# Performance work log

Measured on AMD Instinct MI355X. Metric: run time of the kernel, lower is better.

## Reference

```python
"""Hybrid decoder layer: parallel gated token mixers (dilated sliding-window attention,
forgetting attention, memory cross-attention) + squared-ReLU MLP.

Inputs:
  x   (BATCH, SEQ, D_MODEL) residual stream
  mem (BATCH, MEM_LEN, D_MODEL) fixed memory tokens
  per-layer parameters stacked on a leading DEPTH axis.
Output: (BATCH, SEQ, D_MODEL) residual stream after DEPTH layers.
"""
import jax, jax.numpy as jnp
from jax import lax

D_MODEL = 1024
BATCH = 8
SEQ = 4096
DEPTH = 1

HEAD_DIM = 64
DIL_GROUPS = ((128, 1), (512, 4), (2048, 16))
N_DIL_GROUPS = 3
DIL_HEADS = 4
DIL_WIDTH = N_DIL_GROUPS * DIL_HEADS * HEAD_DIM
DIL_OUT = DIL_HEADS * HEAD_DIM
FOX_HEADS = 8
FOX_WIDTH = FOX_HEADS * HEAD_DIM
MEM_HEADS = 4
MEM_HEAD_DIM = 128
MEM_WIDTH = MEM_HEADS * MEM_HEAD_DIM
MEM_LEN = 256
ROT_DIM = HEAD_DIM // 4
ROPE_THETA = 500000.0
D_FF = 4 * D_MODEL
N_BRANCH = 3
BLOCK_Q = 128
IN_SPLITS = (DIL_WIDTH, DIL_WIDTH, DIL_WIDTH, FOX_WIDTH, FOX_WIDTH, FOX_WIDTH, FOX_HEADS, MEM_WIDTH)
IN_WIDTH = 3 * DIL_WIDTH + 3 * FOX_WIDTH + FOX_HEADS + MEM_WIDTH
EPS = 1e-6


def rmsnorm(x, g):
    xf = x.astype(jnp.float32)
    y = xf * lax.rsqrt(jnp.mean(xf * xf, axis=-1, keepdims=True) + EPS)
    return (y * g.astype(jnp.float32)).astype(x.dtype)


def partial_rope(x, cos, sin):
    half = ROT_DIM // 2
    c = cos[None, :, None, None, :].astype(x.dtype)
    s = sin[None, :, None, None, :].astype(x.dtype)
    x1 = x[..., :half]
    x2 = x[..., half:ROT_DIM]
    return jnp.concatenate([x1 * c - x2 * s, x2 * c + x1 * s, x[..., ROT_DIM:]], axis=-1)


def banded_causal_attention(q, k, v, n_back):
    """Causal window attention: query n sees keys n-n_back..n. q,k,v: (G, N, H, E).
    Returns out (G, N, H, E) float32 and log-sum-exp (G, N, H) float32."""
    G, N, H, E = q.shape
    C = n_back
    nb = -(-N // C)
    pad = nb * C - N
    padw = ((0, 0), (0, pad), (0, 0), (0, 0))
    qb = jnp.pad(q.astype(jnp.float32), padw).reshape(G, nb, C, H, E)
    kb = jnp.pad(k.astype(jnp.float32), padw).reshape(G, nb, C, H, E)
    vb = jnp.pad(v.astype(jnp.float32), padw).reshape(G, nb, C, H, E)
    k_prev = jnp.concatenate([jnp.zeros_like(kb[:, :1]), kb[:, :-1]], axis=1)
    v_prev = jnp.concatenate([jnp.zeros_like(vb[:, :1]), vb[:, :-1]], axis=1)
    kk = jnp.concatenate([k_prev, kb], axis=2)
    vv = jnp.concatenate([v_prev, vb], axis=2)
    s = jnp.einsum('gbqhe,gbkhe->gbhqk', qb, kk) * (HEAD_DIM ** -0.5)
    qi = jnp.arange(C)[:, None]
    kj = jnp.arange(2 * C)[None, :]
    dist = qi + C - kj
    in_band = (dist >= 0) & (dist <= n_back)
    blk_ok = (jnp.arange(nb)[:, None] > 0) | (jnp.arange(2 * C)[None, :] >= C)
    mask = in_band[None, :, :] & blk_ok[:, None, :]
    s = jnp.where(mask[None, :, None], s, -jnp.inf)
    m = jnp.max(s, axis=-1, keepdims=True)
    p = jnp.exp(s - m)
    den = jnp.sum(p, axis=-1, keepdims=True)
    out = jnp.einsum('gbhqk,gbkhe->gbqhe', p, vv) / den.transpose(0, 1, 3, 2, 4)
    lse = (m + jnp.log(den))[..., 0].transpose(0, 1, 3, 2)
    out = out.reshape(G, nb * C, H, E)[:, :N]
    lse = lse.reshape(G, nb * C, H)[:, :N]
    return out, lse


def dilated_group(q, k, v, window, dilation):
    """Query t attends to t, t-d, t-2d, ..., t-window (strided gather by residue class).
    q,k,v: (B, T, H, E)."""
    B, T, H, E = q.shape
    n = T // dilation

    def to_sub(a):
        return a.reshape(B, n, dilation, H, E).transpose(0, 2, 1, 3, 4).reshape(B * dilation, n, H, E)

    out, lse = banded_causal_attention(to_sub(q), to_sub(k), to_sub(v), window // dilation)
    out = out.reshape(B, dilation, n, H, E).transpose(0, 2, 1, 3, 4).reshape(B, T, H, E)
    lse = lse.reshape(B, dilation, n, H).transpose(0, 2, 1, 3).reshape(B, T, H)
    return out, lse


def fox_attention(q, k, v, logf):
    """Forgetting attention, causal, swept over 128-query blocks.
    q,k,v: (B, T, H, E); logf: (B, T, H) log forget gates. Returns (B, T, H*E) float32."""
    B, T, H, E = q.shape
    nq = T // BLOCK_Q
    kf = k.astype(jnp.float32)
    vf = v.astype(jnp.float32)
    c = jnp.cumsum(logf.astype(jnp.float32), axis=1)
    q_blocks = q.astype(jnp.float32).reshape(B, nq, BLOCK_Q, H, E).transpose(1, 0, 2, 3, 4)
    c_blocks = c.reshape(B, nq, BLOCK_Q, H).transpose(1, 0, 2, 3)
    starts = jnp.arange(nq) * BLOCK_Q
    c_keys = c.transpose(0, 2, 1)
    key_pos = jnp.arange(T)

    def one_block(args):
        qi, ci, start = args
        s = jnp.einsum('bqhe,bkhe->bhqk', qi, kf) * (HEAD_DIM ** -0.5)
        s = s + ci.transpose(0, 2, 1)[..., None] - c_keys[:, :, None, :]
        qpos = start + jnp.arange(BLOCK_Q)
        s = jnp.where(key_pos[None, :] <= qpos[:, None], s, -jnp.inf)
        p = jax.nn.softmax(s, axis=-1)
        return jnp.einsum('bhqk,bkhe->bqhe', p, vf)

    out = lax.map(one_block, (q_blocks, c_blocks, starts))
    return out.transpose(1, 0, 2, 3, 4).reshape(B, T, H * E)


def setup_inputs(seed: int = 0) -> dict:
    key = jax.random.key(seed)
    ks = jax.random.split(key, 24)
    L, D = DEPTH, D_MODEL

    def nrm(k, shape, fan_in):
        return jax.random.normal(k, shape, jnp.float32) * (fan_in ** -0.5)

    def gain(k, shape):
        return 1.0 + 0.05 * jax.random.normal(k, shape, jnp.float32)

    return {
        "x": jax.random.normal(ks[0], (BATCH, SEQ, D), jnp.float32),
        "mem": jax.random.normal(ks[1], (BATCH, MEM_LEN, D), jnp.float32),
        "g_mix": gain(ks[2], (L, D)),
        "w_in": nrm(ks[3], (L, D, IN_WIDTH), D),
        "b_f": 3.0 + 0.1 * jax.random.normal(ks[4], (L, FOX_HEADS), jnp.float32),
        "g_qA": gain(ks[5], (L, HEAD_DIM)),
        "g_kA": gain(ks[6], (L, HEAD_DIM)),
        "g_qB": gain(ks[7], (L, HEAD_DIM)),
        "g_kB": gain(ks[8], (L, HEAD_DIM)),
        "g_mem": gain(ks[9], (L, D)),
        "w_mem_kv": nrm(ks[10], (L, D, 2 * MEM_WIDTH), D),
        "g_qM": gain(ks[11], (L, MEM_HEAD_DIM)),
        "g_kM": gain(ks[12], (L, MEM_HEAD_DIM)),
        "w_gate": nrm(ks[13], (L, D, N_BRANCH * D), D),
        "b_gate": 0.1 * jax.random.normal(ks[14], (L, N_BRANCH * D), jnp.float32),
        "w_br_a": nrm(ks[15], (L, DIL_OUT, D), DIL_OUT),
        "w_br_b": nrm(ks[16], (L, FOX_WIDTH, D), FOX_WIDTH),
        "w_br_m": nrm(ks[17], (L, MEM_WIDTH, D), MEM_WIDTH),
        "w_out": nrm(ks[18], (L, D, D), D),
        "g_mlp": gain(ks[19], (L, D)),
        "w_up": nrm(ks[20], (L, D, D_FF), D),
        "w_down": nrm(ks[21], (L, D_FF, D), D_FF),
    }


def reference(x, mem, g_mix, w_in, b_f, g_qA, g_kA, g_qB, g_kB, g_mem, w_mem_kv, g_qM, g_kM,
              w_gate, b_gate, w_br_a, w_br_b, w_br_m, w_out, g_mlp, w_up, w_down):
    B, T, D = x.shape
    dt = x.dtype
    inv_freq = ROPE_THETA ** (-jnp.arange(0, ROT_DIM, 2, dtype=jnp.float32) / ROT_DIM)
    ang = jnp.arange(T, dtype=jnp.float32)[:, None] * inv_freq[None, :]
    cos, sin = jnp.cos(ang), jnp.sin(ang)
    offs = []
    acc = 0
    for w in IN_SPLITS[:-1]:
        acc += w
        offs.append(acc)

    for l in range(DEPTH):
        h = rmsnorm(x, g_mix[l])
        proj = h @ w_in[l]
        qa, ka, va, qb, kb, vb, fl, qm = jnp.split(proj, offs, axis=-1)

        qa = partial_rope(rmsnorm(qa.reshape(B, T, N_DIL_GROUPS, DIL_HEADS, HEAD_DIM), g_qA[l]), cos, sin)
        ka = partial_rope(rmsnorm(ka.reshape(B, T, N_DIL_GROUPS, DIL_HEADS, HEAD_DIM), g_kA[l]), cos, sin)
        va = va.reshape(B, T, N_DIL_GROUPS, DIL_HEADS, HEAD_DIM)
        outs, lses = [], []
        for gi, (win, dil) in enumerate(DIL_GROUPS):
            o, s = dilated_group(qa[:, :, gi], ka[:, :, gi], va[:, :, gi], win, dil)
            outs.append(o)
            lses.append(s)
        alpha = jax.nn.softmax(jnp.stack(lses, axis=0), axis=0)
        ya = jnp.sum(alpha[..., None] * jnp.stack(outs, axis=0), axis=0).reshape(B, T, DIL_OUT).astype(dt)

        qb = rmsnorm(qb.reshape(B, T, FOX_HEADS, HEAD_DIM), g_qB[l])
        kb = rmsnorm(kb.reshape(B, T, FOX_HEADS, HEAD_DIM), g_kB[l])
        vb = vb.reshape(B, T, FOX_HEADS, HEAD_DIM)
        logf = jax.nn.log_sigmoid(fl.astype(jnp.float32) + b_f[l].astype(jnp.float32))
        yb = fox_attention(qb, kb, vb, logf).astype(dt)

        mem_n = rmsnorm(mem, g_mem[l])
        km, vm = jnp.split(mem_n @ w_mem_kv[l], 2, axis=-1)
        km = rmsnorm(km.reshape(B, MEM_LEN, MEM_HEADS, MEM_HEAD_DIM), g_kM[l]).astype(jnp.float32)
        vm = vm.reshape(B, MEM_LEN, MEM_HEADS, MEM_HEAD_DIM).astype(jnp.float32)
        qm = rmsnorm(qm.reshape(B, T, MEM_HEADS, MEM_HEAD_DIM), g_qM[l]).astype(jnp.float32)
        sm = jnp.einsum('bthe,bshe->bhts', qm, km) * (MEM_HEAD_DIM ** -0.5)
        pm = jax.nn.softmax(sm, axis=-1)
        ym = jnp.einsum('bhts,bshe->bthe', pm, vm).reshape(B, T, MEM_WIDTH).astype(dt)

        gates = jax.nn.sigmoid(h @ w_gate[l] + b_gate[l]).reshape(B, T, N_BRANCH, D)
        merged = (gates[:, :, 0] * (ya @ w_br_a[l])
                  + gates[:, :, 1] * (yb @ w_br_b[l])
                  + gates[:, :, 2] * (ym @ w_br_m[l]))
        x = x + merged @ w_out[l]

        h2 = rmsnorm(x, g_mlp[l])
        x = x + jnp.square(jax.nn.relu(h2 @ w_up[l])) @ w_down[l]
    return x
```

## Files before the change

### kernel.hip

```cpp
#include <hip/hip_runtime.h>
#include <hip/hip_cooperative_groups.h>
#include <cstdio>
#include <cstdint>
namespace cg = cooperative_groups;

#ifndef MK_MULTI
#define MK_MULTI 0
#endif

#define LAS __attribute__((address_space(3)))
typedef unsigned short bf16_t;
typedef short bf16x8 __attribute__((ext_vector_type(8)));
typedef short s16x4 __attribute__((ext_vector_type(4)));
typedef float f32x4 __attribute__((ext_vector_type(4)));
typedef float f32x16 __attribute__((ext_vector_type(16)));
typedef unsigned u32x4 __attribute__((ext_vector_type(4)));
typedef unsigned u32x2 __attribute__((ext_vector_type(2)));

constexpr int B_ = 8, T_ = 4096, DM = 1024, M_ = B_ * T_;
constexpr int NPH = 8;
constexpr float EPS_ = 1e-6f;
constexpr float LOG2E = 1.4426950408889634f, LN2 = 0.6931471805599453f;
constexpr float QSCALE = 0.125f * LOG2E;
constexpr float QSCALE_M = 0.08838834764831845f * LOG2E;

constexpr size_t MiB = 1u << 20;
constexpr size_t WS_SSQ = 0, WS_COS = 256 * 1024, WS_SIN = 384 * 1024, WS_BAR = 512 * 1024, WS_BAR_BYTES = 16384;
constexpr size_t WS_LOGF = 1 * MiB, WS_C2 = 2 * MiB, WS_LSE = 3 * MiB, WS_LO = 4 * MiB + 768 * 1024;
constexpr size_t WS_WCAT = 5 * MiB, WS_WBR = 22 * MiB, WS_WOUT = 25 * MiB, WS_WUP = 27 * MiB, WS_WDN = 35 * MiB;
constexpr size_t WS_KM = 43 * MiB, WS_VM = 45 * MiB;
constexpr size_t WS_QA = 48 * MiB, WS_KA = 96 * MiB, WS_VA = 144 * MiB, WS_QB = 192 * MiB, WS_KB = 224 * MiB, WS_VB = 256 * MiB, WS_QM = 288 * MiB;
constexpr size_t WS_GATES = 320 * MiB, WS_END = 512 * MiB;
constexpr size_t WS_MERGED = 48 * MiB, WS_X1B = 320 * MiB, WS_HMID = 48 * MiB;
constexpr size_t DO_DIL = 0, DO_Y = 48 * MiB;
constexpr int LDS_BYTES = 147456;

struct Params { const float* in[22]; float* out; unsigned char* ws; int ph_lo, ph_hi; };

__device__ __forceinline__ unsigned pk2(float lo, float hi) {
    typedef float f2 __attribute__((ext_vector_type(2))); typedef __bf16 b2 __attribute__((ext_vector_type(2)));
    f2 v = {lo, hi}; b2 b = __builtin_convertvector(v, b2); return __builtin_bit_cast(unsigned, b);
}
__device__ __forceinline__ float bf2f(unsigned short u) { return __uint_as_float(((unsigned)u) << 16); }
__device__ __forceinline__ u32x4 pack8(f32x4 a, f32x4 b) { u32x4 w; w.x = pk2(a[0], a[1]); w.y = pk2(a[2], a[3]); w.z = pk2(b[0], b[1]); w.w = pk2(b[2], b[3]); return w; }
__device__ __forceinline__ void unpack8(u32x4 w, f32x4& a, f32x4& b) {
    a[0] = __uint_as_float(w.x << 16); a[1] = __uint_as_float(w.x & 0xffff0000u); a[2] = __uint_as_float(w.y << 16); a[3] = __uint_as_float(w.y & 0xffff0000u);
    b[0] = __uint_as_float(w.z << 16); b[1] = __uint_as_float(w.z & 0xffff0000u); b[2] = __uint_as_float(w.w << 16); b[3] = __uint_as_float(w.w & 0xffff0000u);
}
__device__ __forceinline__ float sigmoidf_(float x) { return __builtin_amdgcn_rcpf(1.0f + __builtin_amdgcn_exp2f(-x * LOG2E)); }

namespace pg8 {
constexpr int BM = 256, BK = 64, HALF = 128, HTB = HALF * BK * 2, STAGE_BYTES = 8 * HTB, NXCD = 8, WGM = 8;
__host__ __device__ __forceinline__ int lds_byte(int r, int c) { const int st = (r >> 4) * 2 + (c >> 5), rr = r & 15, cc = c & 31, ob = rr * 64 + cc * 2; return st * 1024 + (ob ^ (((ob >> 9) & 1) << 5)); }
__host__ __device__ __forceinline__ void stage_rc(int b, int& R, int& C) { const int st = b / 1024, sb = b % 1024, swz = sb ^ (((sb >> 9) & 1) << 5); R = (st >> 1) * 16 + swz / 64; C = (st & 1) * 32 + (swz % 64) / 2; }
__host__ __device__ __forceinline__ int perm32(int rho) { const int n = rho >> 4, i = rho & 15; return 8 * (i >> 2) + 4 * n + (i & 3); }

struct Unit { int pm, pn, k0, nt, tag, first; };
struct Gemm { const bf16_t* A; const bf16_t* Bt; int lda, ldb; };

__device__ __forceinline__ void tile_order(int L, int nM, int nN, int& pm, int& pn) {
    const int nwg = nM * nN; int wgid = L;
    { const int q = nwg / NXCD, r = nwg % NXCD, xcd = wgid % NXCD, off = wgid / NXCD; wgid = (xcd < r ? xcd * (q + 1) : r * (q + 1) + (xcd - r) * q) + off; }
    const int nig = WGM * nN, gid = wgid / nig, fm = gid * WGM, gsz = (nM - fm) < WGM ? (nM - fm) : WGM;
// ... 63 lines not shown
        E(acc, cur, wr, wc, fr, fq);
        if (!has_next) break;
        if (nxt.first) {
#pragma unroll
            for (int a = 0; a < 2; ++a)
#pragma unroll
                for (int b = 0; b < 2; ++b)
#pragma unroll
                    for (int m = 0; m < 4; ++m)
#pragma unroll
                        for (int n = 0; n < 2; ++n) acc[a][b][m][n] = (f32x4){0.f, 0.f, 0.f, 0.f};
        }
        cur = nxt; cA = nA; cB = nB; ++ui;
        if (wr == 1) PG8_BAR;
    }
    PG8_WAIT_V(0);
    PG8_BAR;
#undef PG8_SA
#undef PG8_SB
#undef PG8_STAGE
#undef PG8_LDA
#undef PG8_LDB
#undef PG8_MMA
#undef PG8_WAIT_V
#undef PG8_WAIT_L
#undef PG8_BAR
#undef PG8_SCHED
}
}

typedef f32x4 Acc[2][2][4][2];

struct EpiP1 {
    bf16_t *QA, *KA, *VA, *QB, *KB, *VB, *QM, *KM, *VM; unsigned char* GATES8;
    const float *g_qA, *g_kA, *g_qB, *g_kB, *b_gate, *cosT, *sinT;

    __device__ __forceinline__ void norm64(Acc& acc, int rowbase, int wc, int fq, const float* gain, float scale, bool rope, bf16_t* base, int hpb, int h, int dl) const {
        const bool dorope = rope && fq < 2;
        const int db0 = dorope ? 4 * fq : 8 * fq, dn = dorope ? 8 : 4;
#pragma unroll
        for (int ai = 0; ai < 2; ++ai)
#pragma unroll
            for (int m = 0; m < 4; ++m) {
                const int mrow = rowbase + ai * 128 + m * 16, b = mrow >> 12, t = mrow & 4095;
                float ss = 0.f;
#pragma unroll
                for (int bj = 0; bj < 2; ++bj)
#pragma unroll
                    for (int n = 0; n < 2; ++n) { const f32x4 x = acc[ai][bj][m][n]; ss += (x[0] * x[0] + x[1] * x[1]) + (x[2] * x[2] + x[3] * x[3]); }
                ss += __shfl_xor(ss, 16); ss += __shfl_xor(ss, 32);
                const float rstd = __builtin_amdgcn_rsqf(ss * (1.0f / 64.0f) + EPS_) * scale;
                f32x4 y[2][2];
#pragma unroll
                for (int n = 0; n < 2; ++n) { y[0][n] = acc[ai][0][m][n] * rstd * *(const f32x4*)(gain + db0 + dn * n); y[1][n] = acc[ai][1][m][n] * rstd * *(const f32x4*)(gain + 32 + 8 * fq + 4 * n); }
                if (dorope) {
                    const f32x4 c4 = *(const f32x4*)(cosT + t * 8 + 4 * fq), s4 = *(const f32x4*)(sinT + t * 8 + 4 * fq);
                    const f32x4 x1 = y[0][0], x2 = y[0][1];
                    y[0][0] = x1 * c4 - x2 * s4; y[0][1] = x2 * c4 + x1 * s4;
                }
                const int r = t & ((1 << dl) - 1), j = t >> dl;
                const int R = ((b * hpb + h) << 12) + (r << (12 - dl)) + j;
                bf16_t* p = base + (size_t)(R >> 6) * 4096 + (R & 63) * 8 + fq * 512;
#pragma unroll
                for (int bj = 0; bj < 2; ++bj) *(u32x4*)(p + bj * 2048) = pack8(y[bj][0], y[bj][1]);
            }
    }
    __device__ __forceinline__ void v64(Acc& acc, int rowbase, int fq, bf16_t* base, int hpb, int h, int dl) const {
#pragma unroll
        for (int ai = 0; ai < 2; ++ai)
#pragma unroll
            for (int m = 0; m < 4; ++m) {
                const int mrow = rowbase + ai * 128 + m * 16, b = mrow >> 12, t = mrow & 4095;
                const int r = t & ((1 << dl) - 1), j = t >> dl;
                const int R = ((b * hpb + h) << 12) + (r << (12 - dl)) + j;
                bf16_t* p = base + (size_t)(R >> 6) * 4096 + (R & 63) * 32 + fq * 8;
#pragma unroll
                for (int bj = 0; bj < 2; ++bj) *(u32x4*)(p + bj * 2048) = pack8(acc[ai][bj][m][0], acc[ai][bj][m][1]);
            }
    }
    __device__ __forceinline__ void raw128(Acc& acc, int rowbase, int wc, int fq, bf16_t* base, int tl, int lg, bool isv) const {
#pragma unroll
        for (int ai = 0; ai < 2; ++ai)
#pragma unroll
            for (int m = 0; m < 4; ++m) {
                const int mrow = rowbase + ai * 128 + m * 16, b = mrow >> lg, t = mrow & ((1 << lg) - 1);
#pragma unroll
                for (int bj = 0; bj < 2; ++bj) {
                    const int R = ((b * 4 + 2 * tl + bj) << lg) + t;
                    bf16_t* p = isv ? base + (size_t)(R >> 6) * 8192 + wc * 2048 + (R & 63) * 32 + fq * 8
                                    : base + (size_t)(R >> 6) * 8192 + (4 * wc + fq) * 512 + (R & 63) * 8;
                    *(u32x4*)p = pack8(acc[ai][bj][m][0], acc[ai][bj][m][1]);
                }
            }
    }
    __device__ __forceinline__ void operator()(Acc& acc, const pg8::Unit& u, int wr, int wc, int fr_in, int fq_in) const {
        int fr = fr_in, fq = fq_in; asm volatile("" : "+v"(fr), "+v"(fq));
        const int pn = u.pn;
        const int rowbase = u.pm * 256 + wr * 64 + fr;
        if (pn < 15) {
            if (pn < 3)       norm64(acc, rowbase, wc, fq, g_qA, QSCALE, true, QA + (size_t)pn * M_ * 256, 4, wc, 2 * pn);
            else if (pn < 6)  norm64(acc, rowbase, wc, fq, g_kA, 1.0f, true, KA + (size_t)(pn - 3) * M_ * 256, 4, wc, 2 * (pn - 3));
            else if (pn < 9)  v64(acc, rowbase, fq, VA + (size_t)(pn - 6) * M_ * 256, 4, wc, 2 * (pn - 6));
            else if (pn < 11) norm64(acc, rowbase, wc, fq, g_qB, QSCALE, false, QB, 8, 4 * (pn - 9) + wc, 0);
            else if (pn < 13) norm64(acc, rowbase, wc, fq, g_kB, 1.0f, false, KB, 8, 4 * (pn - 11) + wc, 0);
            else              v64(acc, rowbase, fq, VB, 8, 4 * (pn - 13) + wc, 0);
        } else if (pn < 17) {
            raw128(acc, rowbase, wc, fq, QM, pn - 15, 12, false);
        } else if (pn < 29) {
            const int colt = (pn - 17) * 256 + wc * 32 + 8 * fq;
            f32x4 bv[2][2];
#pragma unroll
            for (int bj = 0; bj < 2; ++bj)
#pragma unroll
                for (int n = 0; n < 2; ++n) bv[bj][n] = *(const f32x4*)(b_gate + colt + bj * 128 + 4 * n);
            const int lane_ = fr + 16 * fq, wid_ = wr * 4 + wc;
#pragma unroll
            for (int ai = 0; ai < 2; ++ai)
#pragma unroll
                for (int m = 0; m < 4; ++m) {
                    u32x4 w;
#pragma unroll
                    for (int bj = 0; bj < 2; ++bj)
#pragma unroll
                        for (int n = 0; n < 2; ++n) {
                            const f32x4 v = acc[ai][bj][m][n] + bv[bj][n]; unsigned pk = 0;
#pragma unroll
                            for (int e = 0; e < 4; ++e) { unsigned q = (unsigned)(sigmoidf_(v[e]) * 255.0f + 0.5f); q = q < 1u ? 1u : q; pk |= q << (8 * e); }
                            w[bj * 2 + n] = pk;
                        }
                    *(u32x4*)(GATES8 + ((((((size_t)u.pm * 12 + (pn - 17)) * 2 + ai) * 4 + m) * 8 + wid_) * 64 + lane_) * 16) = w;
                }
        } else {
            const int rb = rowbase - M_;
            if (pn < 31) raw128(acc, rb, wc, fq, KM, pn - 29, 8, false);
            else         raw128(acc, rb, wc, fq, VM, pn - 31, 8, true);
        }
    }
};

struct EpiMerge {
    const unsigned char* GATES8; bf16_t* MERGED;
    __device__ __forceinline__ void operator()(Acc& acc, const pg8::Unit& u, int wr, int wc, int fr_in, int fq_in) const {
        int fr = fr_in, fq = fq_in; asm volatile("" : "+v"(fr), "+v"(fq));
        const int rowbase = u.pm * 256 + wr * 64 + fr, col = u.pn * 256 + wc * 32 + 8 * fq, br = u.tag;
        const int lane_ = fr + 16 * fq, wid_ = wr * 4 + wc;
#pragma unroll
        for (int ai = 0; ai < 2; ++ai)
#pragma unroll
            for (int m = 0; m < 4; ++m) {
                const size_t frag = (((size_t)ai * 4 + m) * 8 + wid_) * 64 + lane_;
                const u32x4 gn = *(const u32x4*)(GATES8 + ((((size_t)u.pm * 12 + br * 4 + u.pn) * 8) * 512 + frag) * 16);
                if (br < 2) {
                    const u32x4 gd = *(const u32x4*)(GATES8 + ((((size_t)u.pm * 12 + (br + 1) * 4 + u.pn) * 8) * 512 + frag) * 16);
#pragma unroll
                    for (int bj = 0; bj < 2; ++bj)
#pragma unroll
                        for (int n = 0; n < 2; ++n)
#pragma unroll
                            for (int e = 0; e < 4; ++e)
                                acc[ai][bj][m][n][e] *= (float)((gn[bj * 2 + n] >> (8 * e)) & 0xffu) * __builtin_amdgcn_rcpf((float)((gd[bj * 2 + n] >> (8 * e)) & 0xffu));
                } else {
                    const int row = rowbase + ai * 128 + m * 16;
#pragma unroll
                    for (int bj = 0; bj < 2; ++bj) {
                        f32x4 o[2];
#pragma unroll
                        for (int n = 0; n < 2; ++n)
#pragma unroll
// ... 83 lines not shown
        const int ti = i / 3, br = i - 3 * ti; const int L = ti * G + c; if (L >= 512) return false;
        pg8::tile_order(L, 128, 4, u.pm, u.pn); u.k0 = (br == 0) ? 0 : (br == 1 ? 256 : 768); u.nt = (br == 0) ? 4 : 8; u.tag = br; u.first = (br == 0); return true; } };

__device__ __forceinline__ float max3f(float a, float b, float c) { float r; asm("v_max3_f32 %0, %1, %2, %3" : "=v"(r) : "v"(a), "v"(b), "v"(c)); return r; }
__device__ __forceinline__ float max2f(float a, float b) { float r; asm("v_max_f32_e32 %0, %1, %2" : "=v"(r) : "v"(a), "v"(b)); return r; }
__device__ __forceinline__ float halfmax(float m) { auto rr = __builtin_amdgcn_permlane32_swap(__float_as_uint(m), __float_as_uint(m), false, false); return max2f(__uint_as_float(rr[0]), __uint_as_float(rr[1])); }
__device__ __forceinline__ float halfsum(float m) { auto rr = __builtin_amdgcn_permlane32_swap(__float_as_uint(m), __float_as_uint(m), false, false); return __uint_as_float(rr[0]) + __uint_as_float(rr[1]); }
__device__ __forceinline__ float rowmax32(f32x16& p0, f32x16& p1) {
    asm volatile("s_nop 15\n\ts_nop 7" : "+v"(p0), "+v"(p1));
    float a = max3f(p0[0], p0[1], p1[0]), b = max3f(p0[2], p0[3], p1[1]); a = max3f(a, p1[2], p1[3]);
#pragma unroll
    for (int r = 4; r < 16; r += 4) { a = max3f(a, p0[r], p0[r + 1]); b = max3f(b, p0[r + 2], p0[r + 3]); a = max3f(a, p1[r], p1[r + 1]); b = max3f(b, p1[r + 2], p1[r + 3]); }
    return halfmax(max2f(a, b));
}

template <int D, int MODE>
__device__ __forceinline__ void attn_unit(LAS unsigned char* lds, const bf16_t* __restrict__ Qs, const bf16_t* __restrict__ Ks, const bf16_t* __restrict__ Vs,
                                          const float* __restrict__ c2s, int qblk, bf16_t* out, int opitch, int orow0, int odl, float* lse, int fox_lo, float smax) {
    constexpr int TB = 128 * D, NP = TB / 16 / 512, KS = D / 16, DB = D / 32, TE = 64 * D;
    constexpr int TPS = (D == 64) ? 2 : 1;
    constexpr int OFF_V = 2 * TPS * TB, OFF_C = 4 * TPS * TB, OFF_O = OFF_C + 2 * TPS * 256, PITCH = 2 * D + 16;
    const int tid = threadIdx.x, lane = tid & 63, wid = __builtin_amdgcn_readfirstlane(tid >> 6), r32 = lane & 31, hi = lane >> 5;
    const int jw = qblk * 256 + 32 * wid;
    int kt_lo = 0, kt_hi = 4;
    if (MODE == 0) { kt_lo = 4 * qblk - 2; if (kt_lo < 0) kt_lo = 0; kt_hi = 4 * qblk + 4; }
    if (MODE == 1) { kt_hi = 4 * qblk + 4; kt_lo = fox_lo; }
    const int ntile = kt_hi - kt_lo, nstep = (ntile + TPS - 1) / TPS;
#define KT(i) ((MODE == 1) ? (kt_hi - 1 - (i)) : (kt_lo + (i)))
    bf16x8 qf[KS];
    { const bf16_t* qp = Qs + (size_t)(jw >> 6) * TE + ((jw & 63) + r32) * 8 + hi * 512;
#pragma unroll
      for (int ks = 0; ks < KS; ++ks) qf[ks] = *(const bf16x8*)(qp + ks * 1024); }
    float cq = 0.f; if (MODE == 1) cq = c2s[jw + r32];
    f32x16 o[DB];
#pragma unroll
    for (int d = 0; d < DB; ++d)
#pragma unroll
        for (int i = 0; i < 16; ++i) o[d][i] = 0.f;
    float mrun = (MODE == 1) ? 0.f : -1e30f, lrun = 0.f; bool started = false; (void)started;
    u32x4 kr[TPS][NP], vr[TPS][NP]; f32x4 cr[TPS];
#pragma unroll
    for (int sb = 0; sb < TPS; ++sb) cr[sb] = (f32x4){0.f, 0.f, 0.f, 0.f};
#define ATT_GLOAD(st_) do { _Pragma("unroll") for (int sb_ = 0; sb_ < TPS; ++sb_) { const int i_ = (st_) * TPS + sb_; if (i_ < ntile) { const int kt_ = KT(i_); \
        const u32x4* kp_ = (const u32x4*)(Ks + (size_t)kt_ * TE) + tid; const u32x4* vp_ = (const u32x4*)(Vs + (size_t)kt_ * TE) + tid; \
        _Pragma("unroll") for (int p_ = 0; p_ < NP; ++p_) { kr[sb_][p_] = kp_[p_ * 512]; vr[sb_][p_] = vp_[p_ * 512]; } \
        if (MODE == 1) { if (tid < 16) cr[sb_] = ((const f32x4*)(c2s + kt_ * 64))[tid]; } } } } while (0)
    constexpr int OFF_F = OFF_O + 8 * 32 * PITCH;
    if (MODE == 1) { if (lane == 0) ((LAS unsigned*)(lds + OFF_F))[wid] = 0u; }
    ATT_GLOAD(0);
    for (int st = 0; st < nstep; ++st) {
#pragma unroll
        for (int sb = 0; sb < TPS; ++sb) { const int slot = (st & 1) * TPS + sb;
          LAS u32x4* kd = (LAS u32x4*)(lds + slot * TB) + tid; LAS u32x4* vd = (LAS u32x4*)(lds + OFF_V + slot * TB) + tid;
#pragma unroll
          for (int p = 0; p < NP; ++p) { kd[p * 512] = kr[sb][p]; vd[p * 512] = vr[sb][p]; }
          if (MODE == 1) { if (tid < 16) ((LAS f32x4*)(lds + OFF_C + slot * 256))[tid] = cr[sb]; } }
        __syncthreads();
        if (MODE == 1) {
            const u32x4 f0 = ((const LAS u32x4*)(lds + OFF_F))[0], f1 = ((const LAS u32x4*)(lds + OFF_F))[1];
            if ((f0.x & f0.y & f0.z & f0.w & f1.x & f1.y & f1.z & f1.w) != 0u) break;
        }
        if (st + 1 < nstep) ATT_GLOAD(st + 1);
#pragma unroll
      for (int sb = 0; sb < TPS; ++sb) {
        const int it = st * TPS + sb; if (it >= ntile) break;
        const int kt = KT(it);
        const int buf = (st & 1) * TPS + sb;
        bool active = true;
        if (MODE == 0) active = (kt * 64 + 63 >= jw - 128) && (kt * 64 <= jw + 31);
        if (MODE == 1) {
            active = (kt * 64 <= jw + 31);
            if (active) { const float cend = ((const LAS float*)(lds + OFF_C + buf * 256))[63];
                active = !started || __builtin_amdgcn_ballot_w64(smax + cq - cend - mrun >= -135.0f) != 0;
                if (!active) { if (lane == 0) ((LAS unsigned*)(lds + OFF_F))[wid] = 1u; } }
        }
        if (active) {
            f32x16 s0, s1;
            if (MODE == 1) {
                const LAS f32x4* cb = (const LAS f32x4*)(lds + OFF_C + buf * 256);
                const float cqm = cq - mrun;
#pragma unroll
                for (int i4 = 0; i4 < 4; ++i4) { const f32x4 c0 = cb[2 * i4 + hi], c1 = cb[8 + 2 * i4 + hi];
#pragma unroll
                    for (int e = 0; e < 4; ++e) { s0[4 * i4 + e] = cqm - c0[e]; s1[4 * i4 + e] = cqm - c1[e]; } }
            } else {
#pragma unroll
                for (int i = 0; i < 16; ++i) { s0[i] = 0.f; s1[i] = 0.f; }
            }
            const LAS unsigned char* kb = lds + buf * TB + hi * 1024 + r32 * 16;
#pragma unroll
            for (int ks = 0; ks < KS; ++ks) {
                const bf16x8 a0 = *(const LAS bf16x8*)(kb + ks * 2048), a1 = *(const LAS bf16x8*)(kb + ks * 2048 + 512);
                s0 = __builtin_amdgcn_mfma_f32_32x32x16_bf16(a0, qf[ks], s0, 0, 0, 0);
                s1 = __builtin_amdgcn_mfma_f32_32x32x16_bf16(a1, qf[ks], s1, 0, 0, 0);
            }
            const int q = jw + r32, key0 = kt * 64 + 4 * hi;
            if (MODE == 0) {
#pragma unroll
                for (int i = 0; i < 16; ++i) { const int key = key0 + 8 * (i >> 2) + (i & 3);
                    if (key > q || key < q - 128) s0[i] = -INFINITY;
                    if (key + 32 > q || key + 32 < q - 128) s1[i] = -INFINITY; }
            }
            if (MODE == 1) {
                if (kt * 64 + 63 > jw) {
#pragma unroll
                    for (int i = 0; i < 16; ++i) { const int key = key0 + 8 * (i >> 2) + (i & 3);
                        if (key > q) s0[i] = -INFINITY;
                        if (key + 32 > q) s1[i] = -INFINITY; }
                }
            }
            const float mx = rowmax32(s0, s1);
            float rs = 0.f;
            if (MODE == 1) {
                if (!started) {
                    started = true; mrun = mx;
#pragma unroll
                    for (int i = 0; i < 16; ++i) { s0[i] -= mx; s1[i] -= mx; }
                } else if (__builtin_amdgcn_ballot_w64(mx > 0.f) != 0) {
                    const float dl = max2f(mx, 0.f), alpha = __builtin_amdgcn_exp2f(-dl);
                    mrun += dl; lrun *= alpha;
#pragma unroll
                    for (int i = 0; i < 16; ++i) { s0[i] -= dl; s1[i] -= dl; }
#pragma unroll
                    for (int d = 0; d < DB; ++d)
#pragma unroll
                        for (int i = 0; i < 16; ++i) o[d][i] *= alpha;
                }
// ... 144 lines not shown
            for (int d = 0; d < 2; ++d)
#pragma unroll
                for (int kk = 0; kk < 4; ++kk) {
                    const s16x4 lo = __builtin_bit_cast(s16x4, __builtin_amdgcn_ds_read_tr16_b64_v4i16((LAS v4i16_t*)(vb + d * 4096 + kk * 1024)));
                    const s16x4 hh = __builtin_bit_cast(s16x4, __builtin_amdgcn_ds_read_tr16_b64_v4i16((LAS v4i16_t*)(vb + d * 4096 + kk * 1024 + 512)));
                    const bf16x8 vf = (bf16x8){lo[0], lo[1], lo[2], lo[3], hh[0], hh[1], hh[2], hh[3]};
                    o[d] = __builtin_amdgcn_mfma_f32_32x32x16_bf16(vf, __builtin_bit_cast(bf16x8, pw[kk]), o[d], 0, 0, 0);
                }
        }
        lrun = halfsum(lrun);
        const float inv = 1.0f / lrun;
        if (hi == 0) cur.lse[(size_t)(cur.orow0 + ((jw + r32) << cur.odl)) * 4] = (mrun + __builtin_amdgcn_logf(lrun)) * LN2;
        LAS unsigned char* stw = lds + OFF_O + wid * (32 * PITCH);
#pragma unroll
        for (int d = 0; d < 2; ++d)
#pragma unroll
            for (int i4 = 0; i4 < 4; ++i4) {
                u32x2 w; w.x = pk2(o[d][4 * i4] * inv, o[d][4 * i4 + 1] * inv); w.y = pk2(o[d][4 * i4 + 2] * inv, o[d][4 * i4 + 3] * inv);
                *(LAS u32x2*)(stw + r32 * PITCH + (32 * d + 8 * i4 + 4 * hi) * 2) = w;
            }
#pragma unroll
        for (int it = 0; it < 4; ++it) {
            const int row = it * 8 + (lane >> 3), ch = lane & 7;
            const u32x4 v = *(const LAS u32x4*)(stw + row * PITCH + ch * 16);
            const int mrow = cur.orow0 + ((jw + row) << cur.odl);
            *(u32x4*)(cur.out + (size_t)mrow * 256 + ch * 8) = v;
        }
        __syncthreads();
        cur = nxt;
    }
#undef DIL_LOAD
}

__device__ __forceinline__ void memnorm_unit(LAS unsigned char* lds, bf16_t* tiles, const float* gain, float scale) {
    int tid = threadIdx.x; asm volatile("" : "+v"(tid));
    const int lane = tid & 63, wid = tid >> 6;
    LAS float* part = (LAS float*)lds;
    u32x4 raw[4][2];
#pragma unroll
    for (int t = 0; t < 4; ++t) { raw[t][0] = *(const u32x4*)(tiles + (size_t)t * 8192 + (2 * wid) * 512 + lane * 8); raw[t][1] = *(const u32x4*)(tiles + (size_t)t * 8192 + (2 * wid + 1) * 512 + lane * 8); }
#pragma unroll
    for (int t = 0; t < 4; ++t) {
        f32x4 a0, a1, b0, b1; unpack8(raw[t][0], a0, a1); unpack8(raw[t][1], b0, b1);
        float ss = 0.f;
#pragma unroll
        for (int e = 0; e < 4; ++e) ss += a0[e] * a0[e] + a1[e] * a1[e] + b0[e] * b0[e] + b1[e] * b1[e];
        part[(t * 8 + wid) * 64 + lane] = ss;
    }
    __syncthreads();
    const f32x4 g0 = *(const f32x4*)(gain + 16 * wid), g1 = *(const f32x4*)(gain + 16 * wid + 4), g2 = *(const f32x4*)(gain + 16 * wid + 8), g3 = *(const f32x4*)(gain + 16 * wid + 12);
#pragma unroll
    for (int t = 0; t < 4; ++t) {
        float tot = 0.f;
#pragma unroll
        for (int w = 0; w < 8; ++w) tot += part[(t * 8 + w) * 64 + lane];
        const float rstd = __builtin_amdgcn_rsqf(tot * (1.0f / 128.0f) + EPS_) * scale;
        f32x4 a0, a1, b0, b1; unpack8(raw[t][0], a0, a1); unpack8(raw[t][1], b0, b1);
        *(u32x4*)(tiles + (size_t)t * 8192 + (2 * wid) * 512 + lane * 8) = pack8(a0 * g0 * rstd, a1 * g1 * rstd);
        *(u32x4*)(tiles + (size_t)t * 8192 + (2 * wid + 1) * 512 + lane * 8) = pack8(b0 * g2 * rstd, b1 * g3 * rstd);
    }
    __syncthreads();
}

__device__ __forceinline__ void cumsum_unit(LAS unsigned char* lds, const float* logf, float* c2, int bh, const float* gq, const float* gk, int* lo_tab) {
    const int tid = threadIdx.x, lane = tid & 63, wid = tid >> 6, b = bh >> 3, h = bh & 7;
    LAS float* wt = (LAS float*)lds;
    LAS float* wstart = (LAS float*)(lds + 64); LAS float* wend = (LAS float*)(lds + 64 + 256);
    float v[8]; float run = 0.f;
#pragma unroll
    for (int k = 0; k < 8; ++k) { run += logf[(size_t)(b * 4096 + tid * 8 + k) * 8 + h]; v[k] = run; }
    float inc = run;
#pragma unroll
    for (int o = 1; o < 64; o <<= 1) { const float t = __shfl_up(inc, o); if (lane >= o) inc += t; }
    if (lane == 63) wt[wid] = inc;
    __syncthreads();
    float pre = inc - run;
    for (int w = 0; w < wid; ++w) pre += wt[w];
#pragma unroll
    for (int k = 0; k < 8; ++k) c2[(size_t)bh * 4096 + tid * 8 + k] = (pre + v[k]) * LOG2E;
    if ((tid & 7) == 0) wstart[tid >> 3] = (pre + v[0]) * LOG2E;
    if ((tid & 7) == 7) wend[tid >> 3] = (pre + v[7]) * LOG2E;
    __syncthreads();
    float gqm = 0.f, gkm = 0.f;
// ... 48 lines not shown
    else { base = P.in[10]; ld = 1024; col = 512 + (2 * (tile - 31) + bj) * 128 + 32 * wc + j; }
}
__device__ __forceinline__ void transpose_item(const float* srcp  , int ldsrc, int k0, const float* kscale, bf16_t* dst, int ldd, int drow0, int dcol0,
                                               LAS float* scr, int lane) {
    float tv[32];
#pragma unroll
    for (int i = 0; i < 32; ++i) { const int kk = 2 * i + (lane >> 5); tv[i] = srcp[(size_t)(k0 + kk) * ldsrc]; }
    if (kscale) {
#pragma unroll
        for (int i = 0; i < 32; ++i) tv[i] *= kscale[k0 + 2 * i + (lane >> 5)];
    }
#pragma unroll
    for (int i = 0; i < 32; ++i) scr[(2 * i + (lane >> 5)) * 33 + (lane & 31)] = tv[i];
    asm volatile("s_waitcnt lgkmcnt(0)" ::: "memory");
    const int c = lane & 7;
#pragma unroll
    for (int jx = 0; jx < 4; ++jx) { const int n = (lane >> 3) + 8 * jx; const LAS float* s = scr + (8 * c) * 33 + n;
        u32x4 o; o.x = pk2(s[0 * 33], s[1 * 33]); o.y = pk2(s[2 * 33], s[3 * 33]); o.z = pk2(s[4 * 33], s[5 * 33]); o.w = pk2(s[6 * 33], s[7 * 33]);
        *(u32x4*)(dst + (size_t)(drow0 + n) * ldd + dcol0 + k0 + 8 * c) = o; }
    asm volatile("s_waitcnt lgkmcnt(0)" ::: "memory");
}

__device__ __forceinline__ void p0_prologue(const Params& P, LAS unsigned char* lds, int vcu, int G) {
    const int tid = threadIdx.x, lane = tid & 63, wave = tid >> 6;
    unsigned char* ws = P.ws;
    const float* w_in = P.in[3];
    LAS float* wfl = (LAS float*)(lds + 73728);
    { float wv[16], gv[16];
#pragma unroll
      for (int j = 0; j < 16; ++j) { const int i = tid + 512 * j, k = i >> 3, c = i & 7; wv[j] = w_in[(size_t)k * 4360 + 3840 + c]; gv[j] = P.in[2][k]; }
#pragma unroll
      for (int j = 0; j < 16; ++j) { const int i = tid + 512 * j, k = i >> 3, c = i & 7; wfl[c * 1024 + k] = wv[j] * gv[j]; } }
    const int gtid = vcu * 512 + tid, GT = G * 512;
    { float* ssq = (float*)(ws + WS_SSQ); for (int i = gtid; i < M_; i += GT) ssq[i] = 0.f; }
    { float* cosT = (float*)(ws + WS_COS); float* sinT = (float*)(ws + WS_SIN);
      for (int i = gtid; i < 4096 * 8; i += GT) { const int t = i >> 3, f = i & 7; const float inv = powf(500000.0f, -(float)(2 * f) / 16.0f); const float ang = (float)t * inv; cosT[i] = cosf(ang); sinT[i] = sinf(ang); } }
    LAS float* scr = (LAS float*)(lds + wave * 8448);
    const int gw = vcu * 8 + wave, NGW = G * 8;
    constexpr int I_CAT = 16 * 264, I_BA = 4 * 32, I_BB = 8 * 32, I_BM = 8 * 32, I_OUT = 16 * 32, I_UP = 16 * 128, I_DN = 64 * 32;
    constexpr int NITEMS = I_CAT + I_BA + I_BB + I_BM + I_OUT + I_UP + I_DN;
    bf16_t* WCAT = (bf16_t*)(ws + WS_WCAT); bf16_t* WBR = (bf16_t*)(ws + WS_WBR); bf16_t* WOUT = (bf16_t*)(ws + WS_WOUT); bf16_t* WUP = (bf16_t*)(ws + WS_WUP); bf16_t* WDN = (bf16_t*)(ws + WS_WDN);
    for (int it = gw; it < NITEMS; it += NGW) {
        int r = it;
        if (r < I_CAT) { const int kb = r / 264, nb = r % 264; const float* base; int ld, col; cat_src(P, nb * 32 + (lane & 31), base, ld, col);
            transpose_item(base + col, ld, kb * 64, nullptr, WCAT, 1024, nb * 32, 0, scr, lane); continue; }
        r -= I_CAT;
        if (r < I_BA) { const int kb = r / 32, nb = r % 32; transpose_item(P.in[15] + nb * 32 + (lane & 31), 1024, kb * 64, nullptr, WBR, 1280, nb * 32, 0, scr, lane); continue; }
        r -= I_BA;
        if (r < I_BB) { const int kb = r / 32, nb = r % 32; transpose_item(P.in[16] + nb * 32 + (lane & 31), 1024, kb * 64, nullptr, WBR, 1280, nb * 32, 256, scr, lane); continue; }
        r -= I_BB;
        if (r < I_BM) { const int kb = r / 32, nb = r % 32; transpose_item(P.in[17] + nb * 32 + (lane & 31), 1024, kb * 64, nullptr, WBR, 1280, nb * 32, 768, scr, lane); continue; }
        r -= I_BM;
        if (r < I_OUT) { const int kb = r / 32, nb = r % 32; transpose_item(P.in[18] + nb * 32 + (lane & 31), 1024, kb * 64, nullptr, WOUT, 1024, nb * 32, 0, scr, lane); continue; }
        r -= I_OUT;
        if (r < I_UP) { const int kb = r / 128, nb = r % 128; transpose_item(P.in[20] + nb * 32 + (lane & 31), 4096, kb * 64, P.in[19], WUP, 1024, nb * 32, 0, scr, lane); continue; }
        r -= I_UP;
        { const int kb = r / 32, nb = r % 32; transpose_item(P.in[21] + nb * 32 + (lane & 31), 1024, kb * 64, nullptr, WDN, 4096, nb * 32, 0, scr, lane); }
    }
    __syncthreads();
    bf16_t* AALL = (bf16_t*)P.out;
    float* logf = (float*)(ws + WS_LOGF);
    const float* bfv = P.in[4];
    constexpr int RB = 2;
    for (int base = gw * RB; base < M_ + 2048; base += NGW * RB) {
        const bool ismem = base >= M_;
        const float* xb = ismem ? P.in[1] + (size_t)(base - M_) * 1024 : P.in[0] + (size_t)base * 1024;
        const float* gp = ismem ? P.in[9] : P.in[2];
// ... 108 lines not shown
            __builtin_amdgcn_fence(__ATOMIC_ACQUIRE, "agent");
            asm volatile("s_waitcnt vmcnt(0)" ::: "memory");
        }
    }
    __syncthreads();
}

__global__ void __launch_bounds__(512, 2) mk_fwd(Params P) {
    extern __shared__ __attribute__((aligned(16))) unsigned char lds_raw[];
    LAS unsigned char* lds = (LAS unsigned char*)lds_raw;
    const int G = gridDim.x, bx = blockIdx.x;
    const int vcu = (G % 8 == 0) ? (bx % 8) * (G / 8) + bx / 8 : bx;
    unsigned char* ws = P.ws;
    const int lo = P.ph_lo, hi = P.ph_hi;
#ifndef PHASE_MASK
#define PHASE_MASK 255
#endif
#define IN(k) (((PHASE_MASK >> (k)) & 1) && lo <= (k) && (k) < hi)
#define SEAM(k) do { if (IN(k) && IN((k) + 1)) { if ((k) == 0) cg::this_grid().sync(); else xcd_barrier(xbar); } } while (0)
    volatile LAS unsigned* xst = (volatile LAS unsigned*)(lds + LDS_BYTES - 64);
    if (threadIdx.x < 2) xst[threadIdx.x] = 0u;
    __syncthreads();
    XcdBarrier xbar; xbar.bar = (unsigned*)(ws + WS_BAR); xbar.x = 0; xbar.st = xst;
    if (hi - lo > 1) xbar = xcd_barrier_post((unsigned*)(ws + WS_BAR), xst);
    bf16_t* AALL = (bf16_t*)P.out;
    bf16_t* DIL = (bf16_t*)((unsigned char*)P.out + DO_DIL);
    bf16_t* Y = (bf16_t*)((unsigned char*)P.out + DO_Y);
    float* LSE = (float*)(ws + WS_LSE);
    float* C2 = (float*)(ws + WS_C2);

    if (IN(0)) { p0_prologue(P, lds, vcu, G); }
    SEAM(0);
    if (IN(1)) {
        pg8::Gemm g{AALL, (const bf16_t*)(ws + WS_WCAT), 1024, 1024};
        SchedP1 S{G, bx};
        EpiP1 E{(bf16_t*)(ws + WS_QA), (bf16_t*)(ws + WS_KA), (bf16_t*)(ws + WS_VA), (bf16_t*)(ws + WS_QB), (bf16_t*)(ws + WS_KB), (bf16_t*)(ws + WS_VB), (bf16_t*)(ws + WS_QM),
                (bf16_t*)(ws + WS_KM), (bf16_t*)(ws + WS_VM), (unsigned char*)(ws + WS_GATES), P.in[5], P.in[6], P.in[7], P.in[8], P.in[14], (const float*)(ws + WS_COS), (const float*)(ws + WS_SIN)};
        pg8::gemm_phase<EpiP1, SchedP1>(lds, g, S, E);
    }
    SEAM(1);
    if (IN(2)) {
        dil_phase(lds, ws, DIL, LSE, bx, G);
        for (int L = bx; L < 512 + 32 + 64; L += G) {
            if (L < 512) {
                memnorm_unit(lds, (bf16_t*)(ws + WS_QM) + (size_t)L * 4 * 8192, P.in[11], QSCALE_M);
            } else if (L < 512 + 32) {
                memnorm_unit(lds, (bf16_t*)(ws + WS_KM) + (size_t)(L - 512) * 4 * 8192, P.in[12], 1.0f);
            } else {
                cumsum_unit(lds, (const float*)(ws + WS_LOGF), C2, L - 544, P.in[7], P.in[8], (int*)(ws + WS_LO));
            }
        }
    }
    SEAM(2);
    if (IN(3)) {
        const int* LO = (const int*)(ws + WS_LO); const float smax_fox = ((const float*)LO)[1024];
        for (int i = 0;; ++i) {
            const int L = (i & 1) ? i * G + (G - 1 - bx) : i * G + bx;
            if (i * G >= 2048) break;
            if (L >= 2048) continue;
            if (L < 1024) {
                const int qblk = 15 - (L >> 6), bh = L & 63, b = bh >> 3, h = bh & 7;
                const size_t Rs = (size_t)bh << 12;
                attn_unit<64, 1>(lds, (const bf16_t*)(ws + WS_QB) + Rs * 64, (const bf16_t*)(ws + WS_KB) + Rs * 64, (const bf16_t*)(ws + WS_VB) + Rs * 64, C2 + Rs, qblk,
                                 Y + 256 + h * 64, 1280, b * 4096, 0, nullptr, LO[bh * 16 + qblk], smax_fox);
            } else if (L < 1536) {
                const int u = L - 1024, bh = u >> 4, qblk = u & 15, b = bh >> 2, h = bh & 3;
                attn_unit<128, 2>(lds, (const bf16_t*)(ws + WS_QM) + ((size_t)bh << 12) * 128, (const bf16_t*)(ws + WS_KM) + ((size_t)bh << 8) * 128, (const bf16_t*)(ws + WS_VM) + ((size_t)bh << 8) * 128,
                                  nullptr, qblk, Y + 768 + h * 128, 1280, b * 4096, 0, nullptr, 0, 0.f);
            } else {
                merge_unit(DIL, LSE, Y, L - 1536);
            }
        }
    }
    SEAM(3);
    if (IN(4)) {
        pg8::Gemm g{Y, (const bf16_t*)(ws + WS_WBR), 1280, 1280};
        SchedP3 S{G, bx};
        EpiMerge E{(const unsigned char*)(ws + WS_GATES), (bf16_t*)(ws + WS_MERGED)};
        pg8::gemm_phase<EpiMerge, SchedP3>(lds, g, S, E);
    }
    SEAM(4);
    if (IN(5)) {
        pg8::Gemm g{(const bf16_t*)(ws + WS_MERGED), (const bf16_t*)(ws + WS_WOUT), 1024, 1024};
        SchedSimple S{G, bx, 4, 16};
        EpiOut E{P.in[0], P.out, (bf16_t*)(ws + WS_X1B), (float*)(ws + WS_SSQ)};
        pg8::gemm_phase<EpiOut, SchedSimple>(lds, g, S, E);
    }
    SEAM(5);
    if (IN(6)) {
        pg8::Gemm g{(const bf16_t*)(ws + WS_X1B), (const bf16_t*)(ws + WS_WUP), 1024, 1024};
        SchedSimple S{G, bx, 16, 16};
        EpiUp E{(const float*)(ws + WS_SSQ), (bf16_t*)(ws + WS_HMID)};
        pg8::gemm_phase<EpiUp, SchedSimple>(lds, g, S, E);
    }
    SEAM(6);
    if (IN(7)) {
        pg8::Gemm g{(const bf16_t*)(ws + WS_HMID), (const bf16_t*)(ws + WS_WDN), 4096, 4096};
        SchedSimple S{G, bx, 4, 64};
        EpiDown E{P.out, (const bf16_t*)(ws + WS_X1B)};
        pg8::gemm_phase<EpiDown, SchedSimple>(lds, g, S, E);
    }
// ... 30 lines not shown
```

Before: 1.510 ms.

## Fold memory-query RMSNorm into attention scores and move cumsum into GEMM phase

The separate memnorm pass over the memory-attention queries is removed. The GEMM epilogue now accumulates per-row sum of squares with atomics. Attention scales the scores by rsqrt times QSCALE_M, and the query gain is folded into the memory key gain. The FoX cumsum units also move onto the last 64 blocks during the projection GEMM when the grid is large. This saves a full read/write of QM, but adds atomics, zeroing of a 32M-float buffer, and the gain folding assumes the query and key gains multiply together cleanly.

```diff
diff --git a/kernel.hip b/kernel.hip
--- a/kernel.hip
+++ b/kernel.hip
@@ -28,7 +28,7 @@
 constexpr size_t WS_SSQ = 0, WS_COS = 256 * 1024, WS_SIN = 384 * 1024, WS_BAR = 512 * 1024, WS_BAR_BYTES = 16384;
 constexpr size_t WS_LOGF = 1 * MiB, WS_C2 = 2 * MiB, WS_LSE = 3 * MiB, WS_LO = 4 * MiB + 768 * 1024;
 constexpr size_t WS_WCAT = 5 * MiB, WS_WBR = 22 * MiB, WS_WOUT = 25 * MiB, WS_WUP = 27 * MiB, WS_WDN = 35 * MiB;
-constexpr size_t WS_KM = 43 * MiB, WS_VM = 45 * MiB;
+constexpr size_t WS_KM = 43 * MiB, WS_VM = 45 * MiB, WS_SSQQ = 47 * MiB;
 constexpr size_t WS_QA = 48 * MiB, WS_KA = 96 * MiB, WS_VA = 144 * MiB, WS_QB = 192 * MiB, WS_KB = 224 * MiB, WS_VB = 256 * MiB, WS_QM = 288 * MiB;
 constexpr size_t WS_GATES = 320 * MiB, WS_END = 512 * MiB;
 constexpr size_t WS_MERGED = 48 * MiB, WS_X1B = 320 * MiB, WS_HMID = 48 * MiB;
@@ -158,7 +158,7 @@
 typedef f32x4 Acc[2][2][4][2];
 
 struct EpiP1 {
-    bf16_t *QA, *KA, *VA, *QB, *KB, *VB, *QM, *KM, *VM; unsigned char* GATES8;
+    bf16_t *QA, *KA, *VA, *QB, *KB, *VB, *QM, *KM, *VM; unsigned char* GATES8; float* SSQQ;
     const float *g_qA, *g_kA, *g_qB, *g_kB, *b_gate, *cosT, *sinT;
 
     __device__ __forceinline__ void norm64(Acc& acc, int rowbase, int wc, int fq, const float* gain, float scale, bool rope, bf16_t* base, int hpb, int h, int dl) const {
@@ -204,7 +204,7 @@
                 for (int bj = 0; bj < 2; ++bj) *(u32x4*)(p + bj * 2048) = pack8(acc[ai][bj][m][0], acc[ai][bj][m][1]);
             }
     }
-    __device__ __forceinline__ void raw128(Acc& acc, int rowbase, int wc, int fq, bf16_t* base, int tl, int lg, bool isv) const {
+    __device__ __forceinline__ void raw128(Acc& acc, int rowbase, int wc, int fq, bf16_t* base, int tl, int lg, bool isv, float* ssq) const {
 #pragma unroll
         for (int ai = 0; ai < 2; ++ai)
 #pragma unroll
@@ -212,6 +212,12 @@
                 const int mrow = rowbase + ai * 128 + m * 16, b = mrow >> lg, t = mrow & ((1 << lg) - 1);
 #pragma unroll
                 for (int bj = 0; bj < 2; ++bj) {
+                    if (ssq) {
+                        const f32x4 x0 = acc[ai][bj][m][0], x1 = acc[ai][bj][m][1];
+                        float ps = (x0[0] * x0[0] + x0[1] * x0[1]) + (x0[2] * x0[2] + x0[3] * x0[3]) + (x1[0] * x1[0] + x1[1] * x1[1]) + (x1[2] * x1[2] + x1[3] * x1[3]);
+                        ps += __shfl_xor(ps, 16); ps += __shfl_xor(ps, 32);
+                        if (fq == 0) atomicAdd(ssq + (size_t)mrow * 4 + 2 * tl + bj, ps);
+                    }
                     const int R = ((b * 4 + 2 * tl + bj) << lg) + t;
                     bf16_t* p = isv ? base + (size_t)(R >> 6) * 8192 + wc * 2048 + (R & 63) * 32 + fq * 8
                                     : base + (size_t)(R >> 6) * 8192 + (4 * wc + fq) * 512 + (R & 63) * 8;
@@ -231,7 +237,7 @@
             else if (pn < 13) norm64(acc, rowbase, wc, fq, g_kB, 1.0f, false, KB, 8, 4 * (pn - 11) + wc, 0);
             else              v64(acc, rowbase, fq, VB, 8, 4 * (pn - 13) + wc, 0);
         } else if (pn < 17) {
-            raw128(acc, rowbase, wc, fq, QM, pn - 15, 12, false);
+            raw128(acc, rowbase, wc, fq, QM, pn - 15, 12, false, SSQQ);
         } else if (pn < 29) {
             const int colt = (pn - 17) * 256 + wc * 32 + 8 * fq;
             f32x4 bv[2][2];
@@ -258,8 +264,8 @@
                 }
         } else {
             const int rb = rowbase - M_;
-            if (pn < 31) raw128(acc, rb, wc, fq, KM, pn - 29, 8, false);
-            else         raw128(acc, rb, wc, fq, VM, pn - 31, 8, true);
+            if (pn < 31) raw128(acc, rb, wc, fq, KM, pn - 29, 8, false, nullptr);
+            else         raw128(acc, rb, wc, fq, VM, pn - 31, 8, true, nullptr);
         }
     }
 };
@@ -409,6 +415,7 @@
 #pragma unroll
       for (int ks = 0; ks < KS; ++ks) qf[ks] = *(const bf16x8*)(qp + ks * 1024); }
     float cq = 0.f; if (MODE == 1) cq = c2s[jw + r32];
+    float rq = 1.f; if (MODE == 2) rq = __builtin_amdgcn_rsqf(c2s[(size_t)(jw + r32) * 4] * (1.0f / 128.0f) + EPS_) * QSCALE_M;
     f32x16 o[DB];
 #pragma unroll
     for (int d = 0; d < DB; ++d)
@@ -470,6 +477,10 @@
                 const bf16x8 a0 = *(const LAS bf16x8*)(kb + ks * 2048), a1 = *(const LAS bf16x8*)(kb + ks * 2048 + 512);
                 s0 = __builtin_amdgcn_mfma_f32_32x32x16_bf16(a0, qf[ks], s0, 0, 0, 0);
                 s1 = __builtin_amdgcn_mfma_f32_32x32x16_bf16(a1, qf[ks], s1, 0, 0, 0);
+            }
+            if (MODE == 2) {
+#pragma unroll
+                for (int i = 0; i < 16; ++i) { s0[i] *= rq; s1[i] *= rq; }
             }
             const int q = jw + r32, key0 = kt * 64 + 4 * hi;
             if (MODE == 0) {
@@ -680,7 +691,7 @@
 #undef DIL_LOAD
 }
 
-__device__ __forceinline__ void memnorm_unit(LAS unsigned char* lds, bf16_t* tiles, const float* gain, float scale) {
+__device__ __forceinline__ void memnorm_unit(LAS unsigned char* lds, bf16_t* tiles, const float* gain, const float* gain2, float scale) {
     int tid = threadIdx.x; asm volatile("" : "+v"(tid));
     const int lane = tid & 63, wid = tid >> 6;
     LAS float* part = (LAS float*)lds;
@@ -696,7 +707,8 @@
         part[(t * 8 + wid) * 64 + lane] = ss;
     }
     __syncthreads();
-    const f32x4 g0 = *(const f32x4*)(gain + 16 * wid), g1 = *(const f32x4*)(gain + 16 * wid + 4), g2 = *(const f32x4*)(gain + 16 * wid + 8), g3 = *(const f32x4*)(gain + 16 * wid + 12);
+    const f32x4 g0 = *(const f32x4*)(gain + 16 * wid) * *(const f32x4*)(gain2 + 16 * wid), g1 = *(const f32x4*)(gain + 16 * wid + 4) * *(const f32x4*)(gain2 + 16 * wid + 4),
+                g2 = *(const f32x4*)(gain + 16 * wid + 8) * *(const f32x4*)(gain2 + 16 * wid + 8), g3 = *(const f32x4*)(gain + 16 * wid + 12) * *(const f32x4*)(gain2 + 16 * wid + 12);
 #pragma unroll
     for (int t = 0; t < 4; ++t) {
         float tot = 0.f;
@@ -811,7 +823,8 @@
 #pragma unroll
       for (int j = 0; j < 16; ++j) { const int i = tid + 512 * j, k = i >> 3, c = i & 7; wfl[c * 1024 + k] = wv[j] * gv[j]; } }
     const int gtid = vcu * 512 + tid, GT = G * 512;
-    { float* ssq = (float*)(ws + WS_SSQ); for (int i = gtid; i < M_; i += GT) ssq[i] = 0.f; }
+    { float* ssq = (float*)(ws + WS_SSQ); for (int i = gtid; i < M_; i += GT) ssq[i] = 0.f;
+      float* ssqq = (float*)(ws + WS_SSQQ); for (int i = gtid; i < M_ * 4; i += GT) ssqq[i] = 0.f; }
     { float* cosT = (float*)(ws + WS_COS); float* sinT = (float*)(ws + WS_SIN);
       for (int i = gtid; i < 4096 * 8; i += GT) { const int t = i >> 3, f = i & 7; const float inv = powf(500000.0f, -(float)(2 * f) / 16.0f); const float ang = (float)t * inv; cosT[i] = cosf(ang); sinT[i] = sinf(ang); } }
     LAS float* scr = (LAS float*)(lds + wave * 8448);
@@ -986,22 +999,21 @@
     if (IN(0)) { p0_prologue(P, lds, vcu, G); }
     SEAM(0);
     if (IN(1)) {
+        if (G >= 224 && bx >= G - 64) cumsum_unit(lds, (const float*)(ws + WS_LOGF), C2, bx - (G - 64), P.in[7], P.in[8], (int*)(ws + WS_LO));
         pg8::Gemm g{AALL, (const bf16_t*)(ws + WS_WCAT), 1024, 1024};
         SchedP1 S{G, bx};
         EpiP1 E{(bf16_t*)(ws + WS_QA), (bf16_t*)(ws + WS_KA), (bf16_t*)(ws + WS_VA), (bf16_t*)(ws + WS_QB), (bf16_t*)(ws + WS_KB), (bf16_t*)(ws + WS_VB), (bf16_t*)(ws + WS_QM),
-                (bf16_t*)(ws + WS_KM), (bf16_t*)(ws + WS_VM), (unsigned char*)(ws + WS_GATES), P.in[5], P.in[6], P.in[7], P.in[8], P.in[14], (const float*)(ws + WS_COS), (const float*)(ws + WS_SIN)};
+                (bf16_t*)(ws + WS_KM), (bf16_t*)(ws + WS_VM), (unsigned char*)(ws + WS_GATES), (float*)(ws + WS_SSQQ), P.in[5], P.in[6], P.in[7], P.in[8], P.in[14], (const float*)(ws + WS_COS), (const float*)(ws + WS_SIN)};
         pg8::gemm_phase<EpiP1, SchedP1>(lds, g, S, E);
     }
     SEAM(1);
     if (IN(2)) {
         dil_phase(lds, ws, DIL, LSE, bx, G);
-        for (int L = bx; L < 512 + 32 + 64; L += G) {
-            if (L < 512) {
-                memnorm_unit(lds, (bf16_t*)(ws + WS_QM) + (size_t)L * 4 * 8192, P.in[11], QSCALE_M);
-            } else if (L < 512 + 32) {
-                memnorm_unit(lds, (bf16_t*)(ws + WS_KM) + (size_t)(L - 512) * 4 * 8192, P.in[12], 1.0f);
-            } else {
-                cumsum_unit(lds, (const float*)(ws + WS_LOGF), C2, L - 544, P.in[7], P.in[8], (int*)(ws + WS_LO));
+        for (int L = bx; L < 32 + 64; L += G) {
+            if (L < 32) {
+                memnorm_unit(lds, (bf16_t*)(ws + WS_KM) + (size_t)L * 4 * 8192, P.in[12], P.in[11], 1.0f);
+            } else if (G < 224) {
+                cumsum_unit(lds, (const float*)(ws + WS_LOGF), C2, L - 32, P.in[7], P.in[8], (int*)(ws + WS_LO));
             }
         }
     }
@@ -1020,7 +1032,7 @@
             } else if (L < 1536) {
                 const int u = L - 1024, bh = u >> 4, qblk = u & 15, b = bh >> 2, h = bh & 3;
                 attn_unit<128, 2>(lds, (const bf16_t*)(ws + WS_QM) + ((size_t)bh << 12) * 128, (const bf16_t*)(ws + WS_KM) + ((size_t)bh << 8) * 128, (const bf16_t*)(ws + WS_VM) + ((size_t)bh << 8) * 128,
-                                  nullptr, qblk, Y + 768 + h * 128, 1280, b * 4096, 0, nullptr, 0, 0.f);
+                                  (const float*)(ws + WS_SSQQ) + (size_t)b * 4096 * 4 + h, qblk, Y + 768 + h * 128, 1280, b * 4096, 0, nullptr, 0, 0.f);
             } else {
                 merge_unit(DIL, LSE, Y, L - 1536);
             }
```

Measured after the change: 1.498 ms. Within noise of the previous version (-0.8%).
